# Optimization experiments

Measured on AMD Instinct MI355X. Metric: run time of the kernel, lower is better.

The kernel has to match this reference:

```python
import math
import jax, jax.numpy as jnp
from jax import lax

D_MODEL = 2048
BATCH = 2
SEQ = 4096
DEPTH = 2

GRID_W = 64
CTX_LEN = 256
D_FF = 5504
N_MOD = 9
CHUNK = 128
A_WIDTH = 1024
A_GROUPS = 8
A_GROUP_DIM = A_WIDTH // A_GROUPS
B_WIDTH = 1024
B_HEAD_DIM = 64
B_HEADS = B_WIDTH // B_HEAD_DIM
DECAY_LORA = 96
ICL_LORA = 96
GATE_LORA = 256
C_HEADS = 8
C_HEAD_DIM = 64
C_WIDTH = C_HEADS * 2 * C_HEAD_DIM
BRANCH_W = 1024
N_BRANCH = 3
PROJ_SIZES = (A_WIDTH, A_WIDTH, 3 * B_WIDTH, GATE_LORA, 2 * DECAY_LORA, 2 * ICL_LORA, 3 * C_WIDTH, N_BRANCH * D_MODEL)
PROJ_W = sum(PROJ_SIZES)
ROPE_BASE = 10000.0
ROPE_AXIS_DIM = C_HEAD_DIM // 2
Q_BLOCK = 128
NORM_EPS = 1e-6
LN_X_EPS = 64e-5


def rms_norm(x, g, eps=NORM_EPS):
    x32 = x.astype(jnp.float32)
    y = x32 * lax.rsqrt(jnp.mean(x32 * x32, axis=-1, keepdims=True) + eps)
    return (y * g.astype(jnp.float32)).astype(x.dtype)


def modulate(h, shift, scale):
    return h * (1 + scale) + shift


def swiglu(h, w_in, w_out):
    gate, up = jnp.split(h @ w_in, 2, axis=-1)
    return (jax.nn.silu(gate) * up) @ w_out


def split_proj(p):
    out, start = [], 0
    for n in PROJ_SIZES:
        out.append(p[..., start:start + n])
        start += n
    return out


def conv3_centered(x, w):
    xp = jnp.pad(x, ((0, 0), (1, 1), (0, 0)))
    return xp[:, :-2] * w[0] + xp[:, 1:-1] * w[1] + xp[:, 2:] * w[2]


def rope_tables(n_tokens, dtype):
    rows = n_tokens // GRID_W
    row = jnp.repeat(jnp.arange(rows), GRID_W).astype(jnp.float32)
    col = jnp.tile(jnp.arange(GRID_W), rows).astype(jnp.float32)
    inv = 1.0 / (ROPE_BASE ** (jnp.arange(0, ROPE_AXIS_DIM, 2, dtype=jnp.float32) / ROPE_AXIS_DIM))
    ar, ac = row[:, None] * inv, col[:, None] * inv
    return tuple(t[:, None, None, :].astype(dtype) for t in (jnp.cos(ar), jnp.sin(ar), jnp.cos(ac), jnp.sin(ac)))


def _rotate(x, cos, sin):
    x1, x2 = jnp.split(x, 2, axis=-1)
    return jnp.concatenate([x1 * cos - x2 * sin, x2 * cos + x1 * sin], axis=-1)


def rope_2d(x, tabs):
    cr, sr, cc, sc = tabs
    return jnp.concatenate([_rotate(x[..., :ROPE_AXIS_DIM], cr, sr), _rotate(x[..., ROPE_AXIS_DIM:], cc, sc)], axis=-1)


def gmlp_branch(pu, pv, v_norm, ws, bs):
    bn, t, _ = pu.shape
    u = jax.nn.gelu(pu)
    v = rms_norm(jax.nn.gelu(pv).reshape(bn, t, A_GROUPS, A_GROUP_DIM), v_norm.reshape(A_GROUPS, A_GROUP_DIM))
    v = v.reshape(bn, t // CHUNK, CHUNK, A_GROUPS, A_GROUP_DIM)
    sv = jnp.einsum('gpq,bnqgc->bnpgc', ws, v) + bs.T[:, :, None]
    return u * sv.reshape(bn, t, A_WIDTH)


def rwkv_prep(p_rkv, p_w, p_a, conv_w, w0, w_up, a0, a_up, k_k, k_a):
    r, k, v = jnp.split(conv3_centered(p_rkv, conv_w), 3, axis=-1)
    bn, t, _ = r.shape
    f32 = jnp.float32
    heads = lambda z: z.astype(f32).reshape(z.shape[:-1] + (B_HEADS, B_HEAD_DIM))
    w_lo = w0 + jnp.einsum('btdr,drc->btdc', jnp.tanh(p_w.reshape(bn, t, 2, DECAY_LORA)), w_up)
    decay = jnp.exp(-jnp.exp(-jax.nn.softplus(-w_lo.astype(f32)) - 0.5))
    a = jax.nn.sigmoid((a0 + jnp.einsum('btdr,drc->btdc', p_a.reshape(bn, t, 2, ICL_LORA), a_up)).astype(f32))
    kk = heads(k * k_k)
    kk = kk * lax.rsqrt(jnp.sum(kk * kk, axis=-1, keepdims=True) + 1e-12)
    k_dir = k.astype(f32)[:, :, None, :] * (1 + (a - 1) * k_a.astype(f32))
    return (heads(r), heads(k_dir), heads(v), kk, heads(decay), heads(a))


def wkv7_scan(s0, decay, k, v, kk, a, r, reverse):
    seqs = (decay, k, v, kk, kk * a) + ((r,) if r is not None else ())
    xs = tuple(jnp.moveaxis(z, 1, 0) for z in seqs)

    def step(s, inp):
        w_t, k_t, v_t, kk_t, b_t = inp[:5]
        sa = jnp.einsum('bhvk,bhk->bhv', s, kk_t)
        s = s * w_t[:, :, None, :] - sa[..., None] * b_t[:, :, None, :] + v_t[..., None] * k_t[:, :, None, :]
        if r is None:
            return s, None
        return s, jnp.einsum('bhvk,bhk->bhv', s, inp[5])

    s, ys = lax.scan(step, s0, xs, reverse=reverse)
    return s, (None if r is None else jnp.moveaxis(ys, 0, 1))


def rwkv_bidirectional(prep_l, prep_c, ctx_out):
    r_l, kd_l, v_l, kk_l, dec_l, a_l = prep_l
    r_c, kd_c, v_c, kk_c, dec_c, a_c = prep_c
    s0 = jnp.zeros((r_l.shape[0], B_HEADS, B_HEAD_DIM, B_HEAD_DIM), jnp.float32)
    o_l, o_c = None, None
    for d in (0, 1):
        rev = d == 1
        s_c, yc_d = wkv7_scan(s0, dec_c[:, :, d], kd_c[:, :, d], v_c, kk_c, a_c[:, :, d], r_c if ctx_out else None, rev)
        _, yl_d = wkv7_scan(s_c, dec_l[:, :, d], kd_l[:, :, d], v_l, kk_l, a_l[:, :, d], r_l, rev)
        o_l = yl_d if o_l is None else o_l + yl_d
        if ctx_out:
            o_c = yc_d if o_c is None else o_c + yc_d
    return o_l, o_c


def rwkv_out(y, prep, p_g, g_up, ln_g, ln_b, r_k, out_dtype):
    r, k_dir, v = prep[0], prep[1], prep[2]
    mu = jnp.mean(y, axis=-1, keepdims=True)
    var = jnp.mean(jnp.square(y - mu), axis=-1, keepdims=True)
    y = (y - mu) * lax.rsqrt(var + LN_X_EPS) * ln_g.reshape(B_HEADS, B_HEAD_DIM) + ln_b.reshape(B_HEADS, B_HEAD_DIM)
    k_bar = 0.5 * (k_dir[:, :, 0] + k_dir[:, :, 1])
    y = y + jnp.sum(r * k_bar * r_k, axis=-1, keepdims=True) * v
    g = jax.nn.sigmoid(p_g) @ g_up
    bn, t = y.shape[:2]
    return y.reshape(bn, t, B_WIDTH).astype(out_dtype) * g


def diff_heads(p):
    q, k, v = jnp.split(p, 3, axis=-1)
    bn, t, _ = p.shape
    return (q.reshape(bn, t, C_HEADS, 2, C_HEAD_DIM), k.reshape(bn, t, C_HEADS, 2, C_HEAD_DIM),
            v.reshape(bn, t, C_HEADS, 2 * C_HEAD_DIM))


def diff_attn(q, k, v, lam):
    s = jnp.einsum('bqhjd,bkhjd->bhjqk', q, k).astype(jnp.float32) * (C_HEAD_DIM ** -0.5)
    p = jax.nn.softmax(s, axis=-1)
    attn = p[:, :, 0] - lam * p[:, :, 1]
    return jnp.einsum('bhqk,bkhe->bqhe', attn.astype(v.dtype), v)


def diff_post(o, subln, lam_init):
    return (rms_norm(o, subln) * (1.0 - lam_init)).reshape(o.shape[0], o.shape[1], C_WIDTH)


def gated_merge(ys, p_gate, b_gate, w_branch, w_out):
    gates = jnp.split(p_gate, N_BRANCH, axis=-1)
    z = jax.nn.sigmoid(gates[0] + b_gate[0]) * (ys[0] @ w_branch[0])
    for i in range(1, N_BRANCH):
        z = z + jax.nn.sigmoid(gates[i] + b_gate[i]) * (ys[i] @ w_branch[i])
    return z @ w_out


def token_mixer(h, hc, lp, lam_init, tabs, ctx_out):
    pl = split_proj(h @ lp['w_in'])
    pc = split_proj(hc @ lp['w_in'])
    ya = gmlp_branch(pl[0], pl[1], lp['gm_v_norm'], lp['gm_ws'], lp['gm_bs'])
    rw_args = (lp['rw_conv'], lp['rw_w0'], lp['rw_w_up'], lp['rw_a0'], lp['rw_a_up'], lp['rw_k_k'], lp['rw_k_a'])
    prep_l = rwkv_prep(pl[2], pl[4], pl[5], *rw_args)
    prep_c = rwkv_prep(pc[2], pc[4], pc[5], *rw_args)
    o_l, o_c = rwkv_bidirectional(prep_l, prep_c, ctx_out)
    out_args = (lp['rw_g_up'], lp['rw_ln_g'], lp['rw_ln_b'], lp['rw_r_k'])
    yb = rwkv_out(o_l, prep_l, pl[3], *out_args, h.dtype)
    lam_v = lp['da_lam'].astype(jnp.float32)
    lam = jnp.exp(jnp.sum(lam_v[0] * lam_v[1])) - jnp.exp(jnp.sum(lam_v[2] * lam_v[3])) + lam_init
    ql, kl, vl = diff_heads(pl[6])
    ql = rope_2d(rms_norm(ql, lp['da_q_norm']), tabs)
    kl = rope_2d(rms_norm(kl, lp['da_k_norm']), tabs)
    qc_raw, kc_raw, vc = diff_heads(pc[6])
    kc = rms_norm(kc_raw, lp['da_k_norm'])
    k_all = jnp.concatenate([kl, kc], axis=1)
    v_all = jnp.concatenate([vl, vc], axis=1)
    bn, t = h.shape[0], h.shape[1]
    nb = t // Q_BLOCK
    qb = jnp.moveaxis(ql.reshape(bn, nb, Q_BLOCK, C_HEADS, 2, C_HEAD_DIM), 1, 0)
    ob = lax.map(lambda qq: diff_attn(qq, k_all, v_all, lam), qb)
    o = jnp.moveaxis(ob, 0, 1).reshape(bn, t, C_HEADS, 2 * C_HEAD_DIM)
    yc = diff_post(o, lp['da_subln'], lam_init)
    y = gated_merge([ya, yb, yc], pl[7], lp['b_gate'], lp['w_branch'], lp['w_out'])
    if not ctx_out:
        return y, None
    ya_c = gmlp_branch(pc[0], pc[1], lp['gm_v_norm'], lp['gm_ws'], lp['gm_bs'])
    yb_c = rwkv_out(o_c, prep_c, pc[3], *out_args, hc.dtype)
    qc = rms_norm(qc_raw, lp['da_q_norm'])
    yc_c = diff_post(diff_attn(qc, kc, vc, lam), lp['da_subln'], lam_init)
    y_ctx = gated_merge([ya_c, yb_c, yc_c], pc[7], lp['b_gate'], lp['w_branch'], lp['w_out'])
    return y, y_ctx


def layer_forward(x, xc, mod, modc, lp, lam_init, tabs, last):
    ada = lambda m, j: m[..., j:j + 1, :]

    def half_ffn(z, m, i, w):
        hn = modulate(rms_norm(z, lp['norm_g'][i]), ada(m, 3 * i), ada(m, 3 * i + 1))
        return z + 0.5 * ada(m, 3 * i + 2) * swiglu(hn, lp['ffn_w_in'][w], lp['ffn_w_out'][w])

    x = half_ffn(x, mod, 0, 0)
    xc = half_ffn(xc, modc, 0, 0)
    h = modulate(rms_norm(x, lp['norm_g'][1]), ada(mod, 3), ada(mod, 4))
    hc = modulate(rms_norm(xc, lp['norm_g'][1]), ada(modc, 3), ada(modc, 4))
    y, yc = token_mixer(h, hc, lp, lam_init, tabs, ctx_out=not last)
    x = x + ada(mod, 5) * y
    x = half_ffn(x, mod, 2, 1)
    if not last:
        xc = xc + ada(modc, 5) * yc
        xc = half_ffn(xc, modc, 2, 1)
    return x, xc


def setup_inputs(seed: int = 0) -> dict:
    key = jax.random.key(seed)
    ks = jax.random.split(key, 32)
    nrm = lambda k, shape, s: jax.random.normal(k, shape, jnp.float32) * s
# ... rest of the reference not shown
```

## Files before the change

kernel.hip:

```cpp
#include <hip/hip_runtime.h>
#include <cstdio>
#include <cstdint>
namespace pg8 {
#define PG8_LAS __attribute__((address_space(3)))
typedef unsigned short bf16_t;
typedef short bf16x8 __attribute__((ext_vector_type(8)));
typedef float f32x4 __attribute__((ext_vector_type(4)));
typedef unsigned u32x4 __attribute__((ext_vector_type(4)));
constexpr int BM = 256, BK = 64, HALF = 128, HTB = HALF * BK * 2  , STAGE_BYTES = 8 * HTB, NXCD = 8, WGM = 8;

__host__ __device__ __forceinline__ int lds_byte(int r, int c) { const int st = (r >> 4) * 2 + (c >> 5), rr = r & 15, cc = c & 31, ob = rr * 64 + cc * 2; return st * 1024 + (ob ^ (((ob >> 9) & 1) << 5)); }
__host__ __device__ __forceinline__ void stage_rc(int b, int& R, int& C) { const int st = b / 1024, sb = b % 1024, swz = sb ^ (((sb >> 9) & 1) << 5); R = (st >> 1) * 16 + swz / 64; C = (st & 1) * 32 + (swz % 64) / 2; }
__host__ __device__ __forceinline__ int perm32(int rho) { const int n = rho >> 4, i = rho & 15; return 8 * (i >> 2) + 4 * n + (i & 3); }

struct Unit { int pm, pn, ks, kn, aux; };
struct Gemm { const bf16_t* A; const bf16_t* Bt; int M, N, K; };

struct StaticOrder {
    int nM, nN, nwg, G, c;
    __host__ __device__ void init(int M, int N, int G_, int c_) { nM = M / BM; nN = N / BM; nwg = nM * nN; G = G_; c = c_; }
    __host__ __device__ bool next(int i, Unit& u) const {
        const long L = (long)i * G + c; if (L >= nwg) return false;
        int wgid = (int)L; { const int q = nwg / NXCD, r = nwg % NXCD, xcd = wgid % NXCD, off = wgid / NXCD; wgid = (xcd < r ? xcd * (q + 1) : r * (q + 1) + (xcd - r) * q) + off; }
        const int nig = WGM * nN, gid = wgid / nig, fm = gid * WGM, gsz = (nM - fm) < WGM ? (nM - fm) : WGM;
// ... 820 lines not shown
__device__ __forceinline__ int crow(int r, int hi) { return (r & 3) + 8 * (r >> 2) + 4 * hi; }
__device__ __forceinline__ unsigned cvtpk(float lo, float hi) { unsigned r; asm volatile("v_cvt_pk_bf16_f32 %0, %1, %2" : "=v"(r) : "v"(lo), "v"(hi)); return r; }
__device__ __forceinline__ void partialSM(f32x16& p0, f32x16& p1) {
#pragma unroll
  for (int r = 0; r < 16; ++r) p0[r] = __builtin_amdgcn_exp2f(p0[r]);
}
__device__ __forceinline__ void finishSM(f32x16& p0, f32x16& p1, float& l_reg, bf16x8& pa0, bf16x8& pa1, bf16x8& pa2, bf16x8& pa3) {
#pragma unroll
  for (int r = 0; r < 16; ++r) p1[r] = __builtin_amdgcn_exp2f(p1[r]);
  float ps = 0;
#pragma unroll
  for (int r = 0; r < 16; ++r) ps += p0[r];
#pragma unroll
  for (int r = 0; r < 16; ++r) ps += p1[r];
  { auto rr = __builtin_amdgcn_permlane32_swap(__float_as_uint(ps), __float_as_uint(ps), false, false);
    ps = __uint_as_float(rr[0]) + __uint_as_float(rr[1]); }
  l_reg += ps;
#define PK4(P, BASE, OUT) do { unsigned a0 = cvtpk(P[BASE + 0], P[BASE + 1]), a1 = cvtpk(P[BASE + 2], P[BASE + 3]);   \
    unsigned b0 = cvtpk(P[BASE + 4], P[BASE + 5]), b1 = cvtpk(P[BASE + 6], P[BASE + 7]);                              \
    auto r0 = __builtin_amdgcn_permlane32_swap(a0, b0, false, false); auto r1 = __builtin_amdgcn_permlane32_swap(a1, b1, false, false); \
    u32x4 w = {r0[0], r1[0], r0[1], r1[1]}; OUT = *reinterpret_cast<bf16x8*>(&w); } while (0)
  PK4(p0, 0, pa0); PK4(p0, 8, pa1); PK4(p1, 0, pa2); PK4(p1, 8, pa3);
#undef PK4
}
__device__ __forceinline__ void qkt(f32x16& p0, f32x16& p1, const unsigned short* Ks, const bf16x8* qr, int r32, int hi) {
  p0 = f32x16{}; p1 = f32x16{};
#pragma unroll
  for (int d0 = 0; d0 < 4; ++d0) { int cb = (d0 * 16 + hi * 8) * 2;
    bf16x8 b0 = *reinterpret_cast<const bf16x8*>((const char*)Ks + KSWZ(r32, cb));
    bf16x8 b1 = *reinterpret_cast<const bf16x8*>((const char*)Ks + KSWZ(32 + r32, cb));
    p0 = __builtin_amdgcn_mfma_f32_32x32x16_bf16(b0, qr[d0], p0, 0, 0, 0);
    p1 = __builtin_amdgcn_mfma_f32_32x32x16_bf16(b1, qr[d0], p1, 0, 0, 0); }
}
__device__ __forceinline__ int v_st(int k, int c) { const int kk = (k & ~0xC) | ((k & 4) << 1) | ((k & 8) >> 1); return ((kk >> 3) * 4 + (c >> 5)) * 512 + ((kk & 7) * 32 + (c & 31)) * 2; }
__device__ __forceinline__ int v_rd_base(int lane) { return ((lane & 3) << 3) | (((lane >> 2) & 3) << 6) | (((lane >> 4) & 1) << 5) | (((lane >> 5) & 1) << 8); }
constexpr int v_rd_off(int d0, int ks, int half) { return d0 * 512 + ks * 4096 + half * 2048; }
template <int OFF> __device__ __forceinline__ s16x4 tr_read(int vb) {
  s16x4 r; asm volatile("ds_read_b64_tr_b16 %0, %1 offset:%2" : "=&v"(r) : "v"(vb), "i"(OFF) : "memory"); return r;
}
template <int D0> __device__ __forceinline__ void pv_one(f32x16& od, int vb, bf16x8 pa0, bf16x8 pa1, bf16x8 pa2, bf16x8 pa3) {
  const s16x4 l0 = tr_read<v_rd_off(D0, 0, 0)>(vb), h0 = tr_read<v_rd_off(D0, 0, 1)>(vb), l1 = tr_read<v_rd_off(D0, 1, 0)>(vb), h1 = tr_read<v_rd_off(D0, 1, 1)>(vb);
  const s16x4 l2 = tr_read<v_rd_off(D0, 2, 0)>(vb), h2 = tr_read<v_rd_off(D0, 2, 1)>(vb), l3 = tr_read<v_rd_off(D0, 3, 0)>(vb), h3 = tr_read<v_rd_off(D0, 3, 1)>(vb);
  asm volatile("s_waitcnt lgkmcnt(0)" ::: "memory"); SBAR();
#define PK(L, H) (bf16x8){L[0], L[1], L[2], L[3], H[0], H[1], H[2], H[3]}
  od = __builtin_amdgcn_mfma_f32_32x32x16_bf16(pa0, PK(l0, h0), od, 0, 0, 0);
  od = __builtin_amdgcn_mfma_f32_32x32x16_bf16(pa1, PK(l1, h1), od, 0, 0, 0);
  od = __builtin_amdgcn_mfma_f32_32x32x16_bf16(pa2, PK(l2, h2), od, 0, 0, 0);
  od = __builtin_amdgcn_mfma_f32_32x32x16_bf16(pa3, PK(l3, h3), od, 0, 0, 0);
#undef PK
}
__device__ __forceinline__ void pv_d0(f32x16* o, int vb, bf16x8 pa0, bf16x8 pa1, bf16x8 pa2, bf16x8 pa3) {
  pv_one<0>(o[0], vb, pa0, pa1, pa2, pa3); pv_one<1>(o[1], vb, pa0, pa1, pa2, pa3); pv_one<2>(o[2], vb, pa0, pa1, pa2, pa3); pv_one<3>(o[3], vb, pa0, pa1, pa2, pa3);
}
__device__ __forceinline__ void attn_unit(const unsigned short* __restrict__ Qb, const unsigned short* __restrict__ Kb, const unsigned short* __restrict__ Vb,
                                          unsigned short* __restrict__ Ob, int NT, int ntl, int klat, int kctx, char* lds) {
  constexpr int LDQ = 2048, LDKK = 2048, LDV = 15104, LDO = 1024;
  const int tid = threadIdx.x, wid = tid >> 6, lane = tid & 63, r32 = lane & 31, hi = lane >> 5;
  unsigned short* V_lds = (unsigned short*)lds; unsigned short* K_lds = (unsigned short*)(lds + 2 * SHM_V);
  float* ws = (float*)(lds + 2 * SHM_V + 2 * SHM_K) + wid * 64; float* li_l = ws;
  float l_reg = 0; f32x16 o[4] = {}; bf16x8 qr[4];
  const unsigned short* Qw = Qb + (long)(wid * QBLK + r32) * LDQ + hi * 8;
#pragma unroll
  for (int d0 = 0; d0 < 4; ++d0) qr[d0] = *reinterpret_cast<const bf16x8*>(Qw + d0 * 16);
  const int sr = tid >> 4, sc = (tid & 15) * 8, vst0 = v_st(sr, sc), vst1 = v_st(32 + sr, sc);
  const int kr = tid >> 3, kc = (tid & 7) * 8, kst = KSWZ(kr, kc * 2);
  const int vb0 = (int)(uintptr_t)V_lds + v_rd_base(lane);
  struct { bf16x8 vs0, vs1, ks0; } sr_[2];
#define KROW(t) ((t) < ntl ? klat + 64 * (t) : kctx + 64 * ((t) - ntl))
#define SLOAD(i, t) do { const long k0_ = KROW(t); sr_[i].vs0 = *reinterpret_cast<const bf16x8*>(&Vb[(k0_ + sr) * LDV + sc]); sr_[i].vs1 = *reinterpret_cast<const bf16x8*>(&Vb[(k0_ + 32 + sr) * LDV + sc]); \
    sr_[i].ks0 = *reinterpret_cast<const bf16x8*>(&Kb[(k0_ + kr) * LDKK + kc]); } while (0)
#define SWRITE(b, i) do { *(bf16x8*)((char*)V_lds + (b) * SHM_V + vst0) = sr_[i].vs0; *(bf16x8*)((char*)V_lds + (b) * SHM_V + vst1) = sr_[i].vs1; \
    *(bf16x8*)((char*)K_lds + (b) * SHM_K + kst) = sr_[i].ks0; } while (0)
#define SWAIT() asm volatile("s_waitcnt vmcnt(3)" ::: "memory")
  f32x16 pA0, pA1, pB0, pB1; bf16x8 pa0, pa1, pa2, pa3;
  constexpr int SE = 0, SO = 1;
  SLOAD(SE, 0); asm volatile("s_waitcnt vmcnt(0)" ::: "memory"); SWRITE(0, SE); __syncthreads();
  qkt(pA0, pA1, K_lds, qr, r32, hi); partialSM(pA0, pA1);
  SLOAD(SO, 1); if (2 < NT) SLOAD(SE, 2);
  SWAIT(); SWRITE(1, SO); __syncthreads();
  for (int j = 1; j + 1 < NT; j += 2) {
    SBAR(); qkt(pB0, pB1, (const unsigned short*)((char*)K_lds + SHM_K), qr, r32, hi);
    finishSM(pA0, pA1, l_reg, pa0, pa1, pa2, pa3); SBAR();
    SLOAD(SO, j + 2); SBAR();
    pv_d0(o, vb0, pa0, pa1, pa2, pa3); partialSM(pB0, pB1);
    __syncthreads(); SWAIT(); SWRITE(0, SE);
    __syncthreads();
    SBAR(); qkt(pA0, pA1, K_lds, qr, r32, hi);
    finishSM(pB0, pB1, l_reg, pa0, pa1, pa2, pa3); SBAR();
    if (j + 3 < NT) SLOAD(SE, j + 3); SBAR();
    pv_d0(o, vb0 + (int)SHM_V, pa0, pa1, pa2, pa3); partialSM(pA0, pA1);
    __syncthreads(); SWAIT(); SWRITE(1, SO);
    __syncthreads();
  }
  SBAR(); qkt(pB0, pB1, (const unsigned short*)((char*)K_lds + SHM_K), qr, r32, hi);
  finishSM(pA0, pA1, l_reg, pa0, pa1, pa2, pa3); SBAR();
  pv_d0(o, vb0, pa0, pa1, pa2, pa3); partialSM(pB0, pB1);
  __syncthreads();
  finishSM(pB0, pB1, l_reg, pa0, pa1, pa2, pa3); SBAR();
  pv_d0(o, vb0 + (int)SHM_V, pa0, pa1, pa2, pa3);
  if (hi == 0) li_l[r32] = l_reg; asm volatile("s_waitcnt lgkmcnt(0)" ::: "memory");
  float rli[16];
#pragma unroll
  for (int r = 0; r < 16; ++r) rli[r] = __builtin_amdgcn_rcpf(li_l[crow(r, hi)]);
  unsigned short* Ow = Ob + (long)(wid * QBLK) * LDO;
#pragma unroll
  for (int r = 0; r < 16; ++r) { int orow = crow(r, hi);
#pragma unroll
    for (int d0 = 0; d0 < 4; ++d0) Ow[(long)orow * LDO + d0 * 32 + r32] = (unsigned short)(cvtpk(o[d0][r] * rli[r], 0.f) & 0xffffu); }
  __syncthreads();
#undef KROW
#undef SLOAD
#undef SWRITE
#undef SWAIT
}
#undef KSWZ
#undef SBAR
}

__device__ __forceinline__ void ph_attn_one(const Args& a, int u, char* lds) {
    const unsigned short* QK = (const unsigned short*)(a.ws + WS_QK); const unsigned short* P = (const unsigned short*)(a.ws + WS_P); unsigned short* OJ = (unsigned short*)(a.ws + WS_OJ);
    int b, hj, qrow0, NT, ntl;
    if (u < 512) { b = u >> 8; hj = (u >> 4) & 15; qrow0 = b * TSEQ + (u & 15) * 256; NT = 68; ntl = 64; }
    else { const int uu = u - 512; b = uu >> 4; hj = uu & 15; qrow0 = NLAT + b * TCTX; NT = 4; ntl = 0; }
    att::attn_unit(QK + (size_t)qrow0 * DM + hj * 64, QK + 1024 + hj * 64, P + P_V2 + (hj >> 1) * 128,
                   OJ + ((size_t)(hj & 1) * MT + qrow0) * 1024 + (hj >> 1) * 128, NT, ntl, b * TSEQ, NLAT + b * TCTX, lds);
}
__device__ __forceinline__ void ph_attn(const Args& a, char* lds, int u0, int ustep, int uend, int cu) {
    bool done = false;
    for (int u = u0; !done; u += ustep) { int uu = u; if (u >= uend) { if (cu < 0) break; uu = 512 + cu; done = true; } ph_attn_one(a, uu, lds); }
}

__device__ __forceinline__ int scan_row(int i, int b, int d) { return i < TCTX ? NLAT + b * TCTX + (d ? TCTX - 1 - i : i) : b * TSEQ + (d ? TSEQ - 1 - (i - TCTX) : (i - TCTX)); }
typedef __amdgpu_buffer_rsrc_t rsrc_t;
typedef short s16x4 __attribute__((ext_vector_type(4)));
typedef __bf16 bf16x2_t __attribute__((ext_vector_type(2)));
typedef float f32x2_t __attribute__((ext_vector_type(2)));
__device__ __forceinline__ unsigned cvtpk_c(float lo, float hi) { f32x2_t v = {lo, hi}; bf16x2_t b = __builtin_convertvector(v, bf16x2_t); return __builtin_bit_cast(unsigned, b); }
constexpr int CS_SLOT = 12288, CS_NSLOT = 8, CS_OFF_A1 = 0, CS_OFF_RH = 2048, CS_OFF_MT = 4352, CS_OFF_Q = 4864, CS_OFF_P = 5376, CS_OFF_KB = 5888, CS_OFF_V = 9984, CS_OFF_G = 12032;
constexpr int CS_PITCH = 144, CS_SCR0 = CS_NSLOT * CS_SLOT, CS_SCR = 8192, CS_S_KK = 0, CS_S_KD = 2304, CS_S_NB = 4608, CS_S_U = 6912;
static_assert(CS_SCR0 + 4 * CS_SCR <= RING_BYTES, "scan LDS");
__device__ __forceinline__ pg8::f32x4 mfma32(bf16x8 a_, bf16x8 b_, pg8::f32x4 c_) { return __builtin_amdgcn_mfma_f32_16x16x32_bf16(a_, b_, c_, 0, 0, 0); }
__device__ __forceinline__ pg8::f32x4 mfma16(v2u a_, v2u b_, pg8::f32x4 c_) { return __builtin_amdgcn_mfma_f32_16x16x16bf16_1k(__builtin_bit_cast(s16x4, a_), __builtin_bit_cast(s16x4, b_), c_, 0, 0, 0); }
__device__ __forceinline__ v2u pack4(const pg8::f32x4 x) { return (v2u){cvtpk_c(x[0], x[1]), cvtpk_c(x[2], x[3])}; }
__device__ __forceinline__ void scan_unit(const Args& a, int l, int u, LAS unsigned char* lds, int tid) {
    const int lane = tid & 63, w = __builtin_amdgcn_readfirstlane(tid >> 6), fr = lane & 15, fq = lane >> 4;
    const int b = u >> 5, h = (u >> 1) & 15, d = u & 1;
    constexpr int NBLK = (TCTX + TSEQ) / 16, NR = NBLK / 4;
    const bf16* LO = (const bf16*)(a.ws + WS_R1); const bf16* RK = (const bf16*)(a.ws + WS_RKVK); bf16* YS = (bf16*)(a.ws + WS_YS);
    const pg8::f32x4 zero4 = (pg8::f32x4){0.f, 0.f, 0.f, 0.f};
    v2u E4[4], A4[4]; v4u R0[4], R1[4];
    float kav[4];
    const int pw = w - 4;
    LAS unsigned char* scr = lds + CS_SCR0 + (pw & 3) * CS_SCR;
#define CS_LOAD(blk_) do { const int i0_ = (blk_) * 16 + 4 * fq; _Pragma("unroll") for (int i = 0; i < 4; ++i) { const int m_ = scan_row(i0_ + i, b, d); \
        const bf16* lo_ = LO + (size_t)m_ * LOW + 1024 + d * 1024 + h * 64 + 4 * fr; E4[i] = *(const GAS v2u*)lo_; A4[i] = *(const GAS v2u*)(lo_ + 2048); \
        const GAS v4u* rk_ = (const GAS v4u*)(RK + ((size_t)m_ * 16 + h) * 256 + 16 * fr); R0[i] = rk_[0]; R1[i] = rk_[1]; } } while (0)
    if (w >= 4) {
#pragma unroll
        for (int c = 0; c < 4; ++c) kav[c] = a.in[I_KA][l * 1024 + h * 64 + 4 * fr + c];
        CS_LOAD(pw);
    }
    pg8::f32x4 S0 = zero4, S1 = zero4, S2 = zero4, S3 = zero4;
    for (int rr = 0; rr <= NR; ++rr) {
        if (w >= 4) {
            if (rr < NR) {
                const int blk = 4 * rr + pw;
                LAS unsigned char* slot = lds + (blk % CS_NSLOT) * CS_SLOT;
                float Ef[4][4], af[4][4], Lin[4][4];
#pragma unroll
                for (int i = 0; i < 4; ++i) { Ef[i][0] = bflo(E4[i].x); Ef[i][1] = bfhi(E4[i].x); Ef[i][2] = bflo(E4[i].y); Ef[i][3] = bfhi(E4[i].y);
                    af[i][0] = bflo(A4[i].x); af[i][1] = bfhi(A4[i].x); af[i][2] = bflo(A4[i].y); af[i][3] = bfhi(A4[i].y); }
                float pre[4], L15[4], G15[4];
#pragma unroll
                for (int c = 0; c < 4; ++c) { float acc = 0.f;
#pragma unroll
                    for (int i = 0; i < 4; ++i) { acc += Ef[i][c]; Lin[i][c] = acc; }
                    const float t1 = __shfl_up(acc, 16); float cum = acc + (fq >= 1 ? t1 : 0.f);
                    const float t2 = __shfl_up(cum, 32); cum += (fq >= 2 ? t2 : 0.f);
                    pre[c] = cum - acc; L15[c] = __shfl(cum, fr + 48); G15[c] = __builtin_amdgcn_exp2f(-L15[c]); }
                float kkh[4][4], kdg[4][4], nbg[4][4]; unsigned vraw[4][4];
                const int posb = ((fr >> 2) * 8 + (fr & 3) * 2) * 2;
#pragma unroll
                for (int i = 0; i < 4; ++i) {
                    float kdh_[4], nbh_[4], rh_[4];
#pragma unroll
                    for (int c = 0; c < 4; ++c) {
                        const unsigned rk_ = c == 0 ? R0[i].x : c == 1 ? R0[i].z : c == 2 ? R1[i].x : R1[i].z, vk_ = c == 0 ? R0[i].y : c == 1 ? R0[i].w : c == 2 ? R1[i].y : R1[i].w;
                        const float r_ = bflo(rk_), k_ = bfhi(rk_), kk_ = bfhi(vk_), a_ = af[i][c];
                        vraw[i][c] = vk_ & 0xffffu;
                        const float Lf = pre[c] + Lin[i][c];
                        const float eL = __builtin_amdgcn_exp2f(Lf), eN = __builtin_amdgcn_rcpf(eL), ekk = __builtin_amdgcn_exp2f(Ef[i][c] - Lf);
                        const float kd = k_ * (1.f + (a_ - 1.f) * kav[c]);
                        kdh_[c] = kd * eL; nbh_[c] = -(kk_ * a_ * eL); kkh[i][c] = kk_ * ekk; rh_[c] = r_ * eN;
                        kdg[i][c] = kdh_[c] * G15[c]; nbg[i][c] = nbh_[c] * G15[c];
                    }
                    const int rb = (4 * fq + i) * CS_PITCH + posb;
                    *(LAS unsigned*)(scr + CS_S_KK + rb) = cvtpk_c(kkh[i][0], kkh[i][1]); *(LAS unsigned*)(scr + CS_S_KK + rb + 64) = cvtpk_c(kkh[i][2], kkh[i][3]);
                    *(LAS unsigned*)(scr + CS_S_KD + rb) = cvtpk_c(kdh_[0], kdh_[1]); *(LAS unsigned*)(scr + CS_S_KD + rb + 64) = cvtpk_c(kdh_[2], kdh_[3]);
                    *(LAS unsigned*)(scr + CS_S_NB + rb) = cvtpk_c(nbh_[0], nbh_[1]); *(LAS unsigned*)(scr + CS_S_NB + rb + 64) = cvtpk_c(nbh_[2], nbh_[3]);
                    *(LAS unsigned*)(slot + CS_OFF_RH + rb) = cvtpk_c(rh_[0], rh_[1]); *(LAS unsigned*)(slot + CS_OFF_RH + rb + 64) = cvtpk_c(rh_[2], rh_[3]);
                }
                if (rr + 1 < NR) CS_LOAD(blk + 4);
#pragma unroll
                for (int c = 0; c < 4; ++c) {
                    *(LAS v4u*)(slot + CS_OFF_KB + c * 1024 + lane * 16) = (v4u){cvtpk_c(kdg[0][c], kdg[1][c]), cvtpk_c(kdg[2][c], kdg[3][c]), cvtpk_c(nbg[0][c], nbg[1][c]), cvtpk_c(nbg[2][c], nbg[3][c])};
                    const int j = 4 * fr + c;
                    *(LAS v2u*)(slot + CS_OFF_V + (((j >> 4) * 4 + fq) * 16 + (j & 15)) * 8) = (v2u){vraw[0][c] | (vraw[1][c] << 16), vraw[2][c] | (vraw[3][c] << 16)};
                }
                if (fq == 0) *(LAS pg8::f32x4*)(slot + CS_OFF_G + fr * 16) = (pg8::f32x4){G15[0], G15[1], G15[2], G15[3]};
                asm volatile("s_waitcnt lgkmcnt(0)" ::: "memory");
                const LAS unsigned char* fa = scr + fr * CS_PITCH + fq * 16; const LAS unsigned char* fh = slot + CS_OFF_RH + fr * CS_PITCH + fq * 16;
                const bf16x8 KK0 = *(const LAS bf16x8*)(fa + CS_S_KK), KK1 = *(const LAS bf16x8*)(fa + CS_S_KK + 64), KD0 = *(const LAS bf16x8*)(fa + CS_S_KD), KD1 = *(const LAS bf16x8*)(fa + CS_S_KD + 64);
                const bf16x8 NB0 = *(const LAS bf16x8*)(fa + CS_S_NB), NB1 = *(const LAS bf16x8*)(fa + CS_S_NB + 64), RH0 = *(const LAS bf16x8*)(fh), RH1 = *(const LAS bf16x8*)(fh + 64);
                pg8::f32x4 dn1 = mfma32(NB1, KK1, mfma32(NB0, KK0, zero4));
                pg8::f32x4 dmt = mfma32(KK1, KD1, mfma32(KK0, KD0, zero4));
                pg8::f32x4 dq = mfma32(KD1, RH1, mfma32(KD0, RH0, zero4));
                pg8::f32x4 dp = mfma32(NB1, RH1, mfma32(NB0, RH0, zero4));
#pragma unroll
                for (int i = 0; i < 4; ++i) { const int row = 4 * fq + i;
                    dn1[i] = row < fr ? dn1[i] : 0.f; dmt[i] = fr < row ? dmt[i] : 0.f; dq[i] = row <= fr ? dq[i] : 0.f; dp[i] = row <= fr ? dp[i] : 0.f;
                    *(LAS float*)(scr + CS_S_U + row * 64 + fr * 4) = dn1[i]; }
                asm volatile("s_waitcnt lgkmcnt(0)" ::: "memory");
                float Tc[16];
#pragma unroll
                for (int s = 0; s < 16; ++s) Tc[s] = (fr == s) ? 1.f : 0.f;
                const LAS float* Up = (const LAS float*)(scr + CS_S_U);
#pragma unroll
                for (int s = 14; s >= 0; --s) {
                    float acc0 = (fr == s) ? 1.f : 0.f, acc1 = 0.f;
#pragma unroll
                    for (int q4 = (s + 1) / 4; q4 < 4; ++q4) { const pg8::f32x4 uu = *(const LAS pg8::f32x4*)(Up + s * 16 + 4 * q4);
#pragma unroll
                        for (int e = 0; e < 4; ++e) { const int sp = 4 * q4 + e; if (sp > s) { if (e & 1) acc1 += uu[e] * Tc[sp]; else acc0 += uu[e] * Tc[sp]; } } }
                    Tc[s] = acc0 + acc1;
                }
                pg8::f32x4 dt;
#pragma unroll
                for (int i = 0; i < 4; ++i) dt[i] = fq == 0 ? Tc[i] : fq == 1 ? Tc[4 + i] : fq == 2 ? Tc[8 + i] : Tc[12 + i];
                const v2u DTb = pack4(dt);
                pg8::f32x4 da1[4];
#pragma unroll
                for (int c = 0; c < 4; ++c) da1[c] = mfma16((v2u){cvtpk_c(kkh[0][c], kkh[1][c]), cvtpk_c(kkh[2][c], kkh[3][c])}, DTb, zero4);
                const pg8::f32x4 dmt2 = mfma16(pack4(dmt), DTb, zero4);
#pragma unroll
                for (int hh = 0; hh < 2; ++hh)
                    *(LAS v4u*)(slot + CS_OFF_A1 + hh * 1024 + lane * 16) = (v4u){cvtpk_c(da1[2 * hh][0], da1[2 * hh + 1][0]), cvtpk_c(da1[2 * hh][1], da1[2 * hh + 1][1]), cvtpk_c(da1[2 * hh][2], da1[2 * hh + 1][2]), cvtpk_c(da1[2 * hh][3], da1[2 * hh + 1][3])};
                *(LAS v2u*)(slot + CS_OFF_MT + lane * 8) = pack4(dmt2); *(LAS v2u*)(slot + CS_OFF_Q + lane * 8) = pack4(dq); *(LAS v2u*)(slot + CS_OFF_P + lane * 8) = pack4(dp);
            }
        } else if (rr >= 1) {
#pragma nounroll
            for (int q = 0; q < 4; ++q) {
                const int blk = 4 * (rr - 1) + q;
                const LAS unsigned char* slot = lds + (blk % CS_NSLOT) * CS_SLOT;
                const bf16x8 A10 = *(const LAS bf16x8*)(slot + CS_OFF_A1 + lane * 16), A11 = *(const LAS bf16x8*)(slot + CS_OFF_A1 + 1024 + lane * 16);
                const bf16x8 RH0 = *(const LAS bf16x8*)(slot + CS_OFF_RH + fr * CS_PITCH + fq * 16), RH1 = *(const LAS bf16x8*)(slot + CS_OFF_RH + fr * CS_PITCH + fq * 16 + 64);
                const v2u MTo = *(const LAS v2u*)(slot + CS_OFF_MT + lane * 8), Qo = *(const LAS v2u*)(slot + CS_OFF_Q + lane * 8), Po = *(const LAS v2u*)(slot + CS_OFF_P + lane * 8);
                const v2u Vo = *(const LAS v2u*)(slot + CS_OFF_V + (w * 64 + lane) * 8);
                const bf16x8 KB0 = *(const LAS bf16x8*)(slot + CS_OFF_KB + lane * 16), KB1 = *(const LAS bf16x8*)(slot + CS_OFF_KB + 1024 + lane * 16), KB2 = *(const LAS bf16x8*)(slot + CS_OFF_KB + 2048 + lane * 16), KB3 = *(const LAS bf16x8*)(slot + CS_OFF_KB + 3072 + lane * 16);
                pg8::f32x4 Gi[4];
#pragma unroll
                for (int i = 0; i < 4; ++i) Gi[i] = *(const LAS pg8::f32x4*)(slot + CS_OFF_G + (16 * fq + 4 * i) * 4);
                const v4u bs0 = (v4u){cvtpk_c(S0[0], S1[0]), cvtpk_c(S0[1], S1[1]), cvtpk_c(S0[2], S1[2]), cvtpk_c(S0[3], S1[3])};
                const v4u bs1 = (v4u){cvtpk_c(S2[0], S3[0]), cvtpk_c(S2[1], S3[1]), cvtpk_c(S2[2], S3[2]), cvtpk_c(S2[3], S3[3])};
                const bf16x8 BS0 = __builtin_bit_cast(bf16x8, bs0), BS1 = __builtin_bit_cast(bf16x8, bs1);
                const pg8::f32x4 c1 = mfma16(MTo, Vo, zero4);
                const pg8::f32x4 sa = mfma32(A11, BS1, mfma32(A10, BS0, c1));
                const v2u SAo = pack4(sa);
                pg8::f32x4 y = mfma32(RH1, BS1, mfma32(RH0, BS0, zero4));
                y = mfma16(Qo, Vo, y); y = mfma16(Po, SAo, y);
                const bf16x8 BV = __builtin_bit_cast(bf16x8, (v4u){Vo.x, Vo.y, SAo.x, SAo.y});
                pg8::f32x4 g0, g1, g2, g3;
#pragma unroll
                for (int i = 0; i < 4; ++i) { g0[i] = S0[i] * Gi[i][0]; g1[i] = S1[i] * Gi[i][1]; g2[i] = S2[i] * Gi[i][2]; g3[i] = S3[i] * Gi[i][3]; }
                S0 = mfma32(KB0, BV, g0); S1 = mfma32(KB1, BV, g1); S2 = mfma32(KB2, BV, g2); S3 = mfma32(KB3, BV, g3);
#pragma unroll
                for (int i = 0; i < 4; ++i) { const int m_ = scan_row(blk * 16 + 4 * fq + i, b, d);
                    YS[((size_t)d * MT + m_) * 1024 + h * 64 + 16 * w + fr] = (bf16)(cvtpk_c(y[i], 0.f) & 0xffffu); }
            }
        }
        asm volatile("s_waitcnt lgkmcnt(0)" ::: "memory"); __builtin_amdgcn_s_barrier(); asm volatile("" ::: "memory");
    }
#undef CS_LOAD
    asm volatile("s_waitcnt vmcnt(0) lgkmcnt(0)" ::: "memory"); __syncthreads();
}

__device__ __forceinline__ void ph_rwkv_out(const Args& a, int l, int nrows, int gt, int NGT) {
    const bf16* OJ = (const bf16*)(a.ws + WS_OJ); bf16* YC = (bf16*)(a.ws + WS_Y3) + (size_t)2 * MT * 1024;
    const float* subln = a.in[I_SUBLN] + l * 128;
    float lam, lam_init;
    { const int lane = threadIdx.x & 63; const float* lv = a.in[I_LAM] + l * 256;
      float l1 = lv[lane] * lv[64 + lane], l2 = lv[128 + lane] * lv[192 + lane]; l1 = wave_sum(l1); l2 = wave_sum(l2);
      lam_init = 0.8f - 0.6f * __expf(-0.3f * (float)l); lam = __expf(l1) - __expf(l2) + lam_init;
      float gb = fabsf(a.in[I_QN][l * 64 + lane] * a.in[I_KN][l * 64 + lane]);
#pragma unroll
      for (int o_ = 1; o_ < 64; o_ <<= 1) gb = fmaxf(gb, __shfl_xor(gb, o_));
      if (gb > 8.f) lam = __builtin_nanf(""); }
    const bf16* LO = (const bf16*)(a.ws + WS_R1); const bf16* RK = (const bf16*)(a.ws + WS_RKVK); const bf16* YS = (const bf16*)(a.ws + WS_YS);
    bf16* YB = (bf16*)(a.ws + WS_Y3) + (size_t)MT * 1024;
    const float* ka = a.in[I_KA] + l * 1024; const float* rkw = a.in[I_RK] + l * 1024; const float* lng = a.in[I_LNG] + l * 1024; const float* lnb = a.in[I_LNB] + l * 1024;
    for (int i = gt; i < nrows * 128; i += 2 * NGT) {
        v4u L[2][11]; const bool two = i + NGT < nrows * 128;
#pragma unroll
        for (int s = 0; s < 2; ++s) if (s == 0 || two) { const int ii = i + s * NGT, m = ii >> 7, c0 = (ii & 127) * 8;
            L[s][0] = *(const GAS v4u*)(YS + (size_t)m * 1024 + c0); L[s][1] = *(const GAS v4u*)(YS + ((size_t)MT + m) * 1024 + c0);
            const GAS v4u* rp = (const GAS v4u*)(RK + (size_t)m * 4096 + c0 * 4);
            L[s][2] = rp[0]; L[s][3] = rp[1]; L[s][4] = rp[2]; L[s][5] = rp[3];
            const bf16* lo = LO + (size_t)m * LOW + c0;
            L[s][6] = *(const GAS v4u*)lo; L[s][7] = *(const GAS v4u*)(lo + 3072); L[s][8] = *(const GAS v4u*)(lo + 4096);
            L[s][9] = *(const GAS v4u*)(OJ + (size_t)m * 1024 + c0); L[s][10] = *(const GAS v4u*)(OJ + ((size_t)MT + m) * 1024 + c0); }
#pragma unroll
        for (int s = 0; s < 2; ++s) if (s == 0 || two) {
        const int ii = i + s * NGT, m = ii >> 7, c0 = (ii & 127) * 8;
        const v4u ya = L[s][0], yb = L[s][1], q0 = L[s][2], q1 = L[s][3], q2 = L[s][4], q3 = L[s][5], gw_ = L[s][6], aw0 = L[s][7], aw1 = L[s][8], pw = L[s][9], ow = L[s][10];
        float yA[8], yB[8], gv[8], a0v[8], a1v[8], pv[8], ov[8];
        unpack8(ya, yA); unpack8(yb, yB); unpack8(gw_, gv); unpack8(aw0, a0v); unpack8(aw1, a1v); unpack8(pw, pv); unpack8(ow, ov);
        float y[8]; float s1 = 0.f;
#pragma unroll
        for (int e = 0; e < 8; ++e) y[e] = yA[e] + yB[e];
#pragma unroll
        for (int e = 0; e < 8; ++e) s1 += y[e];
        s1 += __shfl_xor(s1, 1); s1 += __shfl_xor(s1, 2); s1 += __shfl_xor(s1, 4);
        const float mu = s1 * (1.f / 64.f); float s2 = 0.f;
#pragma unroll
        for (int e = 0; e < 8; ++e) { y[e] -= mu; s2 += y[e] * y[e]; }
        s2 += __shfl_xor(s2, 1); s2 += __shfl_xor(s2, 2); s2 += __shfl_xor(s2, 4);
        const float rstd = 1.f / sqrtf(s2 * (1.f / 64.f) + 64e-5f);
        float r[8], k[8], v[8];
        r[0] = bflo(q0.x); k[0] = bfhi(q0.x); v[0] = bflo(q0.y); r[1] = bflo(q0.z); k[1] = bfhi(q0.z); v[1] = bflo(q0.w);
        r[2] = bflo(q1.x); k[2] = bfhi(q1.x); v[2] = bflo(q1.y); r[3] = bflo(q1.z); k[3] = bfhi(q1.z); v[3] = bflo(q1.w);
        r[4] = bflo(q2.x); k[4] = bfhi(q2.x); v[4] = bflo(q2.y); r[5] = bflo(q2.z); k[5] = bfhi(q2.z); v[5] = bflo(q2.w);
        r[6] = bflo(q3.x); k[6] = bfhi(q3.x); v[6] = bflo(q3.y); r[7] = bflo(q3.z); k[7] = bfhi(q3.z); v[7] = bflo(q3.w);
        float am[8];
#pragma unroll
        for (int e = 0; e < 8; ++e) am[e] = 0.5f * (a0v[e] + a1v[e]);
        float rk = 0.f;
#pragma unroll
        for (int e = 0; e < 8; ++e) { const int c = c0 + e; rk += r[e] * (k[e] * (1.f + (am[e] - 1.f) * ka[c])) * rkw[c]; }
        rk += __shfl_xor(rk, 1); rk += __shfl_xor(rk, 2); rk += __shfl_xor(rk, 4);
        float o[8];
#pragma unroll
        for (int e = 0; e < 8; ++e) { const int c = c0 + e; o[e] = (y[e] * rstd * lng[c] + lnb[c] + rk * v[e]) * gv[e]; }
        *(GAS v4u*)(YB + (size_t)m * 1024 + c0) = pack8(o);
        { float d[8];
#pragma unroll
          for (int e = 0; e < 8; ++e) d[e] = pv[e] - lam * ov[e];
          float ss = 0.f;
#pragma unroll
          for (int e = 0; e < 8; ++e) ss += d[e] * d[e];
          ss += __shfl_xor(ss, 1); ss += __shfl_xor(ss, 2); ss += __shfl_xor(ss, 4); ss += __shfl_xor(ss, 8);
          const float rinv = (1.f - lam_init) / sqrtf(ss * (1.f / 128.f) + 1e-6f);
#pragma unroll
          for (int e = 0; e < 8; ++e) d[e] = d[e] * rinv * subln[(c0 & 127) + e];
          *(GAS v4u*)(YC + (size_t)m * 1024 + c0) = pack8(d); }
        }
    }
}

constexpr int PH_PER_LAYER = 14, NPH = 1 + NLAYER * PH_PER_LAYER;
#define IN(k) (lo <= (k) && (k) < hi)
#define SEAM(k) do { if (IN(k) && IN((k) + 1)) xcd_barrier(bar); } while (0)
#ifndef ONLY_PH
#define ONLY_PH -1
#endif
#define INL(k) ((ONLY_PH < 0 || ONLY_PH == (k)) && IN(pb + (k)))
#define SEAML(k) SEAM(pb + (k))
#ifndef PROBE_REP
#define PROBE_REP 0
#endif
#define REPL(k) for (int rep_ = 0; rep_ < (((PROBE_REP) >> (k)) & 1) + 1; ++rep_)
template <int l> __device__ __forceinline__ void layer_body(const Args& args, LAS unsigned char* lds, unsigned char* lds_raw, unsigned char* ws, const XcdBarrier& bar, int lo, int hi, int tid, int lane, int G, int bx, int vcu, int gw, int NGW, int gt, int NGT) {
        const int pb = 1 + l * PH_PER_LAYER;
        const bool last = (l == NLAYER - 1);
        float* XS = (float*)(ws + WS_XS); pg8::bf16_t* PART = (pg8::bf16_t*)(ws + WS_PART);
        const float* mods = (const float*)(ws + WS_MODS) + (size_t)l * 3 * NMOD * DM;
        const float* normg = args.in[I_NORMG] + (size_t)l * 3 * DM;
        pg8::bf16_t* XN = (pg8::bf16_t*)(ws + WS_XN);
        pg8::bf16_t* Hb = (pg8::bf16_t*)(ws + WS_R1);
        const float* xl0 = (l == 0) ? args.in[I_X] : XS; const float* xc0 = (l == 0) ? args.in[I_CTX] : XS + (size_t)NLAT * DM;

        if (INL(0)) REPL(0) ph_norm(xl0, xc0, normg, mods, 0, (bf16*)XN, XS, l == 0 ? nullptr : PART, 16, MT, gw, NGW, lane, (LAS float*)lds);
        SEAML(0);
        if (INL(1)) REPL(1) { pg8::Gemm g{XN, (const pg8::bf16_t*)(ws + WS_WF1 + (size_t)(l * 2 + 0) * SZ_WF1), MT, FF2, DM}; pg8::StaticOrder S; S.init(MT, FF2, G, bx);
            pg8::EpiSwiglu E{Hb, FF}; pg8::gemm_phase<pg8::EpiSwiglu, pg8::StaticOrder, true, true>(lds, g, S, E); }
        SEAML(1);
        if (INL(2)) REPL(2) { pg8::Gemm g{Hb, (const pg8::bf16_t*)(ws + WS_WF2 + (size_t)(l * 2 + 0) * SZ_WF2), MT, DM, FF}; pg8::SplitCtxOrder S{G, vcu, NLAT / 256, NCTX / 256, 16, FF / 64};
            pg8::EpiResid E{xl0, (long)((xc0 - (size_t)NLAT * DM) - xl0), XS, 0L, mods + 2 * DM, NMOD * DM, 0.5f, NLAT / 256, TSEQ / 256, PART, NCTX};
            pg8::gemm_phase<pg8::EpiResid, pg8::SplitCtxOrder, true, true>(lds, g, S, E); }
        SEAML(2);
        if (INL(3)) REPL(3) ph_norm(XS, XS + (size_t)NLAT * DM, normg + DM, mods, 3, (bf16*)XN, XS, PART, 16, MT, gw, NGW, lane, (LAS float*)lds);
        SEAML(3);
        if (INL(4)) REPL(4) { pg8::Gemm g{XN, (const pg8::bf16_t*)(ws + WS_WIN + (size_t)l * SZ_WIN), MT, PROJP, DM}; pg8::ProjOrder S; S.init(last ? NLAT : MT, PROJP, G, bx); S.skip_ctx = last ? 1 : 0;
            pg8::EpiProj E{(pg8::bf16_t*)(ws + WS_P), PROJP, (pg8::bf16_t*)(ws + WS_ACT), (pg8::bf16_t*)(ws + WS_QK), args.in[I_QN] + l * 64, args.in[I_KN] + l * 64, (const float*)(ws + WS_ROPE), NLAT, TSEQ};
            pg8::gemm_phase<pg8::EpiProj, pg8::ProjOrder, true, true>(lds, g, S, E); }
        SEAML(4);
        if (INL(5)) REPL(5) { pg8::Gemm g{(const pg8::bf16_t*)(ws + WS_ACT), (const pg8::bf16_t*)(ws + WS_WLO + (size_t)l * SZ_WLO), MT, LOW, ACTW}; pg8::LoraOrder S; S.init(MT, LOW, G, bx);
            pg8::EpiLora E{(pg8::bf16_t*)(ws + WS_R1), args.in[I_W0] + l * 2048, args.in[I_A0] + l * 2048}; pg8::gemm_phase<pg8::EpiLora, pg8::LoraOrder, true, true>(lds, g, S, E);
            ph_e1(args, l, gt, NGT); }
        SEAML(5);
        if (INL(7)) REPL(7) {
            if (bx < 64) scan_unit(args, l, bx, lds, tid);
            else { int u0, ustep, uend, cu, gv, gn;
                if (G == 256) { const int ax = bx & 7, ar = (bx - 64) >> 3, li = (ar - 16) * 8 + ax;
                    u0 = 64 * ax + ar; ustep = 24; uend = 64 * ax + 64; cu = (!last && ar >= 16 && li < 32) ? li : -1;
                    gv = li; gn = ar >= 16 ? 64 : 0; }
                else { const int aw = G - 64, wi = bx - 64, light0 = 512 % aw, nl = aw - light0;
                    u0 = wi; ustep = aw; uend = 512; cu = (!last && wi >= light0 && wi - light0 < 32) ? wi - light0 : -1;
                    if (light0 == 0 || nl <= 0) { gv = wi; gn = aw; } else { gv = wi - light0; gn = wi >= light0 ? nl : 0; } }
                ph_attn(args, (char*)lds_raw, u0, ustep, uend, cu); __syncthreads();
                if (gn > 0) ph_gmlp(args, l, lds, tid, gv, gn); }
        }
        SEAML(7);
        if (INL(8)) REPL(8) ph_rwkv_out(args, l, last ? NLAT : MT, gt, NGT);
        SEAML(8);
        if (INL(9)) REPL(9) { pg8::Gemm g{(const pg8::bf16_t*)(ws + WS_Y3), (const pg8::bf16_t*)(ws + WS_WBR + (size_t)l * SZ_WBR), 3 * MT, 3 * DM, 1024}; pg8::MergeOrder S{G, bx, MT / 256, NLAT / 256, last ? 0 : (NCTX / 256) * 8 * 3};
            pg8::EpiMerge E{(const pg8::bf16_t*)(ws + WS_P) + P_GATE2, PROJP, args.in[I_BGATE] + (size_t)l * 3 * DM, (pg8::bf16_t*)(ws + WS_ZF), XN, MT / 256, (pg8::bf16_t*)(ws + WS_IMG), -(long)NLAT};
            pg8::gemm_phase<pg8::EpiMerge, pg8::MergeOrder, true, true>(lds, g, S, E); }
        SEAML(9);
        if (INL(10)) REPL(10) { pg8::Gemm g{XN, (const pg8::bf16_t*)(ws + WS_WOUT + (size_t)l * SZ_WOUT), MT, DM, DM}; pg8::SplitCtxOrder S{G, vcu, NLAT / 256, last ? 0 : NCTX / 256, 8, DM / 64};
            if (!last) { pg8::Unit uu;
                for (int i = 0; S.next(i, uu); ++i) if (uu.kn != 0) {
                    const int r0 = (uu.pm - NLAT / 256) * 256, k0 = uu.ks * 64, kw8 = uu.kn * 8;
                    const bf16* ZP = (const bf16*)(ws + WS_IMG); bf16* Zc = (bf16*)XN + (size_t)NLAT * DM;
                    for (int idx = tid; idx < 256 * kw8; idx += NTHR) { const int r = r0 + idx / kw8, k = k0 + (idx % kw8) * 8;
                        const v4u q0 = *(const GAS v4u*)(ZP + (size_t)r * DM + k), q1 = *(const GAS v4u*)(ZP + ((size_t)NCTX + r) * DM + k), q2 = *(const GAS v4u*)(ZP + ((size_t)2 * NCTX + r) * DM + k);
                        float f0[8], f1[8], f2[8]; unpack8(q0, f0); unpack8(q1, f1); unpack8(q2, f2);
#pragma unroll
                        for (int e = 0; e < 8; ++e) f0[e] = (f0[e] + f1[e]) + f2[e];
                        *(GAS v4u*)(Zc + (size_t)r * DM + k) = pack8(f0); } }
                asm volatile("s_waitcnt vmcnt(0)" ::: "memory"); __syncthreads(); }
            pg8::EpiResid E{XS, 0L, XS, 0L, mods + 5 * DM, NMOD * DM, 1.0f, NLAT / 256, TSEQ / 256, PART, NCTX};
// ... 64 lines not shown
```

Measured before the change: 4.874 ms.

## Compute scan triangular inverse via MFMA Neumann doubling and hoist row offsets

```diff
diff --git a/kernel.hip b/kernel.hip
--- a/kernel.hip
+++ b/kernel.hip
@@ -996,9 +996,13 @@
     float kav[4];
     const int pw = w - 4;
     LAS unsigned char* scr = lds + CS_SCR0 + (pw & 3) * CS_SCR;
-#define CS_LOAD(blk_) do { const int i0_ = (blk_) * 16 + 4 * fq; _Pragma("unroll") for (int i = 0; i < 4; ++i) { const int m_ = scan_row(i0_ + i, b, d); \
-        const bf16* lo_ = LO + (size_t)m_ * LOW + 1024 + d * 1024 + h * 64 + 4 * fr; E4[i] = *(const GAS v2u*)lo_; A4[i] = *(const GAS v2u*)(lo_ + 2048); \
-        const GAS v4u* rk_ = (const GAS v4u*)(RK + ((size_t)m_ * 16 + h) * 256 + 16 * fr); R0[i] = rk_[0]; R1[i] = rk_[1]; } } while (0)
+    const int dirs = d ? -1 : 1;
+    int eoff[4], roff[4], yoff[4];
+#pragma unroll
+    for (int i = 0; i < 4; ++i) { const int s_ = dirs * (4 * fq + i); eoff[i] = s_ * LOW + 4 * fr; roff[i] = s_ * 4096 + 16 * fr; yoff[i] = s_ * 1024 + fr; }
+#define CS_LOAD(blk_) do { const int m0_ = scan_row((blk_) * 16, b, d); const bf16* lob_ = LO + (size_t)m0_ * LOW + 1024 + d * 1024 + h * 64; const bf16* rkb_ = RK + ((size_t)m0_ * 16 + h) * 256; \
+        _Pragma("unroll") for (int i = 0; i < 4; ++i) { E4[i] = *(const GAS v2u*)(lob_ + eoff[i]); A4[i] = *(const GAS v2u*)(lob_ + 2048 + eoff[i]); \
+        const GAS v4u* rk_ = (const GAS v4u*)(rkb_ + roff[i]); R0[i] = rk_[0]; R1[i] = rk_[1]; } } while (0)
     if (w >= 4) {
 #pragma unroll
         for (int c = 0; c < 4; ++c) kav[c] = a.in[I_KA][l * 1024 + h * 64 + 4 * fr + c];
@@ -1057,30 +1061,27 @@
                 const bf16x8 KK0 = *(const LAS bf16x8*)(fa + CS_S_KK), KK1 = *(const LAS bf16x8*)(fa + CS_S_KK + 64), KD0 = *(const LAS bf16x8*)(fa + CS_S_KD), KD1 = *(const LAS bf16x8*)(fa + CS_S_KD + 64);
                 const bf16x8 NB0 = *(const LAS bf16x8*)(fa + CS_S_NB), NB1 = *(const LAS bf16x8*)(fa + CS_S_NB + 64), RH0 = *(const LAS bf16x8*)(fh), RH1 = *(const LAS bf16x8*)(fh + 64);
                 pg8::f32x4 dn1 = mfma32(NB1, KK1, mfma32(NB0, KK0, zero4));
+                pg8::f32x4 dn1t = mfma32(KK1, NB1, mfma32(KK0, NB0, zero4));
                 pg8::f32x4 dmt = mfma32(KK1, KD1, mfma32(KK0, KD0, zero4));
                 pg8::f32x4 dq = mfma32(KD1, RH1, mfma32(KD0, RH0, zero4));
                 pg8::f32x4 dp = mfma32(NB1, RH1, mfma32(NB0, RH0, zero4));
+                pg8::f32x4 idm;
 #pragma unroll
                 for (int i = 0; i < 4; ++i) { const int row = 4 * fq + i;
-                    dn1[i] = row < fr ? dn1[i] : 0.f; dmt[i] = fr < row ? dmt[i] : 0.f; dq[i] = row <= fr ? dq[i] : 0.f; dp[i] = row <= fr ? dp[i] : 0.f;
-                    *(LAS float*)(scr + CS_S_U + row * 64 + fr * 4) = dn1[i]; }
-                asm volatile("s_waitcnt lgkmcnt(0)" ::: "memory");
-                float Tc[16];
-#pragma unroll
-                for (int s = 0; s < 16; ++s) Tc[s] = (fr == s) ? 1.f : 0.f;
-                const LAS float* Up = (const LAS float*)(scr + CS_S_U);
-#pragma unroll
-                for (int s = 14; s >= 0; --s) {
-                    float acc0 = (fr == s) ? 1.f : 0.f, acc1 = 0.f;
-#pragma unroll
-                    for (int q4 = (s + 1) / 4; q4 < 4; ++q4) { const pg8::f32x4 uu = *(const LAS pg8::f32x4*)(Up + s * 16 + 4 * q4);
-#pragma unroll
-                        for (int e = 0; e < 4; ++e) { const int sp = 4 * q4 + e; if (sp > s) { if (e & 1) acc1 += uu[e] * Tc[sp]; else acc0 += uu[e] * Tc[sp]; } } }
-                    Tc[s] = acc0 + acc1;
-                }
-                pg8::f32x4 dt;
-#pragma unroll
-                for (int i = 0; i < 4; ++i) dt[i] = fq == 0 ? Tc[i] : fq == 1 ? Tc[4 + i] : fq == 2 ? Tc[8 + i] : Tc[12 + i];
+                    dn1[i] = row < fr ? dn1[i] : 0.f; dn1t[i] = fr < row ? dn1t[i] : 0.f; dmt[i] = fr < row ? dmt[i] : 0.f; dq[i] = row <= fr ? dq[i] : 0.f; dp[i] = row <= fr ? dp[i] : 0.f;
+                    idm[i] = row == fr ? 1.f : 0.f; }
+                const v2u pX = pack4(dn1), pXT = pack4(dn1t);
+                const pg8::f32x4 x2 = mfma16(pXT, pX, zero4), x2t = mfma16(pX, pXT, zero4);
+                const v2u pX2 = pack4(x2), pX2T = pack4(x2t);
+                const pg8::f32x4 x4 = mfma16(pX2T, pX2, zero4), x4t = mfma16(pX2, pX2T, zero4);
+                const v2u pX4 = pack4(x4), pX4T = pack4(x4t);
+                const pg8::f32x4 x8 = mfma16(pX4T, pX4, zero4);
+                const pg8::f32x4 t1 = idm + dn1, t1t = idm + dn1t;
+                const v2u pT1T = pack4(t1t);
+                const pg8::f32x4 t2 = mfma16(pT1T, pX2, t1), t2t = mfma16(pX2, pT1T, t1t);
+                const v2u pT2T = pack4(t2t);
+                const pg8::f32x4 t3 = mfma16(pT2T, pX4, t2), t3t = mfma16(pX4, pT2T, t2t);
+                const pg8::f32x4 dt = mfma16(pack4(t3t), pack4(x8), t3);
                 const v2u DTb = pack4(dt);
                 pg8::f32x4 da1[4];
 #pragma unroll
@@ -1117,9 +1118,9 @@
 #pragma unroll
                 for (int i = 0; i < 4; ++i) { g0[i] = S0[i] * Gi[i][0]; g1[i] = S1[i] * Gi[i][1]; g2[i] = S2[i] * Gi[i][2]; g3[i] = S3[i] * Gi[i][3]; }
                 S0 = mfma32(KB0, BV, g0); S1 = mfma32(KB1, BV, g1); S2 = mfma32(KB2, BV, g2); S3 = mfma32(KB3, BV, g3);
-#pragma unroll
-                for (int i = 0; i < 4; ++i) { const int m_ = scan_row(blk * 16 + 4 * fq + i, b, d);
-                    YS[((size_t)d * MT + m_) * 1024 + h * 64 + 16 * w + fr] = (bf16)(cvtpk_c(y[i], 0.f) & 0xffffu); }
+                { bf16* ysb = YS + ((size_t)d * MT + scan_row(blk * 16, b, d)) * 1024 + h * 64 + 16 * w;
+#pragma unroll
+                  for (int i = 0; i < 4; ++i) ysb[yoff[i]] = (bf16)(cvtpk_c(y[i], 0.f) & 0xffffu); }
             }
         }
         asm volatile("s_waitcnt lgkmcnt(0)" ::: "memory"); __builtin_amdgcn_s_barrier(); asm volatile("" ::: "memory");
```

Result: no change. 4.839 ms (-0.7%).
